# Performance work log

Measured on AMD Instinct MI355X. Metric: run time of the kernel, lower is better.

The kernel has to match this reference:

```python
import functools
import jax, jax.numpy as jnp
from jax import lax

D_MODEL = 2048
BATCH = 4
SEQ = 2048
DEPTH = 1
DEC_BATCH = 32
DEC_SEQ = 1
PAST_LEN = 16384

MIX_WIDTH = D_MODEL
ATTN_WIDTH = MIX_WIDTH // 2
GMLP_WIDTH = MIX_WIDTH - ATTN_WIDTH
HEAD_DIM = 64
N_HEADS = ATTN_WIDTH // HEAD_DIM
N_KV_HEADS = 4
GQA_GROUP = N_HEADS // N_KV_HEADS
KV_WIDTH = N_KV_HEADS * HEAD_DIM
WINDOW = 128
ROPE_THETA = 500000.0
ROPE_DIM = HEAD_DIM // 4
CHUNK = 128
GMLP_GROUP_DIM = 128
N_GMLP_GROUPS = GMLP_WIDTH // GMLP_GROUP_DIM
D_FF = ((8 * D_MODEL // 3 + 127) // 128) * 128
N_SUB = 3
ALPHA = (2.0 * DEPTH) ** 0.25
BETA = (8.0 * DEPTH) ** -0.25
LN_EPS = 1e-5
Q_END = ATTN_WIDTH
K_END = Q_END + KV_WIDTH
V_END = K_END + KV_WIDTH
U_END = V_END + GMLP_WIDTH
IN_WIDTH = U_END + GMLP_WIDTH


def layer_norm(x, g, b):
    xf = x.astype(jnp.float32)
    mu = xf.mean(-1, keepdims=True)
    var = jnp.square(xf - mu).mean(-1, keepdims=True)
    return ((xf - mu) * lax.rsqrt(var + LN_EPS) * g + b).astype(x.dtype)


def rms_norm(x, g):
    xf = x.astype(jnp.float32)
    return (xf * lax.rsqrt(jnp.square(xf).mean(-1, keepdims=True) + LN_EPS) * g).astype(x.dtype)


def partial_rope(x, pos):
    half = ROPE_DIM // 2
    inv = ROPE_THETA ** (-(jnp.arange(half, dtype=jnp.float32) * 2.0) / ROPE_DIM)
    ang = pos.astype(jnp.float32)[:, None] * inv[None, :]
    cos = jnp.cos(ang)[None, :, None, :]
    sin = jnp.sin(ang)[None, :, None, :]
    xr = x[..., :ROPE_DIM].astype(jnp.float32)
    x1, x2 = xr[..., :half], xr[..., half:]
    rot = jnp.concatenate([x1 * cos - x2 * sin, x2 * cos + x1 * sin], -1).astype(x.dtype)
    return jnp.concatenate([rot, x[..., ROPE_DIM:]], -1)


def sink_attention(q, k, v, mask, sinks):
    s = jnp.einsum('...qkgd,...ckd->...kgqc', q.astype(jnp.float32), k.astype(jnp.float32)) * (HEAD_DIM ** -0.5)
    s = jnp.where(mask, s, -jnp.inf)
    sink = sinks.astype(jnp.float32).reshape(N_KV_HEADS, GQA_GROUP, 1, 1)
    m = jnp.maximum(s.max(-1, keepdims=True), sink)
    p = jnp.exp(s - m)
    w = p / (p.sum(-1, keepdims=True) + jnp.exp(sink - m))
    return jnp.einsum('...kgqc,...ckd->...qkgd', w.astype(v.dtype), v)


def spatial_mix(vn, w_s, b_s):
    t = vn.shape[-3]
    w = jnp.where(jnp.tril(jnp.ones((t, t), dtype=bool)), w_s[:, :t, :t], 0.0).astype(vn.dtype)
    mix = jnp.einsum('gij,...jgd->...igd', w, vn)
    return mix + b_s[:, :t].T[:, :, None].astype(vn.dtype)


def gmlp_branch(pu, pv, gn_g, gn_b, w_s, b_s):
    u = jax.nn.gelu(pu)
    v = jax.nn.gelu(pv)
    grp = v.shape[:-1] + (N_GMLP_GROUPS, GMLP_GROUP_DIM)
    vn = layer_norm(v.reshape(grp), gn_g.reshape(N_GMLP_GROUPS, GMLP_GROUP_DIM), gn_b.reshape(N_GMLP_GROUPS, GMLP_GROUP_DIM))
    gated = u.reshape(grp) * spatial_mix(vn, w_s, b_s)
    return gated.reshape(u.shape), vn.reshape(v.shape)


def split_projection(p):
    return p[..., :Q_END], p[..., Q_END:K_END], p[..., K_END:V_END], p[..., V_END:U_END], p[..., U_END:IN_WIDTH]


def mix_output(attn, gm, out_g, w_o):
    merged = jnp.concatenate([rms_norm(attn, out_g[:ATTN_WIDTH]), rms_norm(gm, out_g[ATTN_WIDTH:])], -1)
    return merged @ w_o


def mixer_prompt(h, w_in, sinks, gn_g, gn_b, w_s, b_s, out_g, w_o):
    b, s, _ = h.shape
    q, k, v, pu, pv = split_projection(h @ w_in)
    pos = jnp.arange(s)
    q = partial_rope(q.reshape(b, s, N_HEADS, HEAD_DIM), pos)
    k = partial_rope(k.reshape(b, s, N_KV_HEADS, HEAD_DIM), pos)
    v = v.reshape(b, s, N_KV_HEADS, HEAD_DIM)
    nb = s // WINDOW
    qb = q.reshape(b, nb, WINDOW, N_KV_HEADS, GQA_GROUP, HEAD_DIM)

    def band_keys(t):
        prev = jnp.concatenate([jnp.zeros_like(t[:, :WINDOW]), t[:, :-WINDOW]], 1)
        return jnp.concatenate([prev.reshape(b, nb, WINDOW, N_KV_HEADS, HEAD_DIM),
                                t.reshape(b, nb, WINDOW, N_KV_HEADS, HEAD_DIM)], 2)

    kb, vb = band_keys(k), band_keys(v)
    qi = jnp.arange(WINDOW)[:, None]
    ci = jnp.arange(2 * WINDOW)[None, :]
    rel = WINDOW + qi - ci
    band = (rel >= 0) & (rel < WINDOW)
    valid = band[None] & ((jnp.arange(nb)[:, None, None] > 0) | (ci >= WINDOW)[None])
    attn = sink_attention(qb, kb, vb, valid[:, None, None], sinks).reshape(b, s, ATTN_WIDTH)
    nc = s // CHUNK
    gm, _ = gmlp_branch(pu.reshape(b, nc, CHUNK, GMLP_WIDTH), pv.reshape(b, nc, CHUNK, GMLP_WIDTH), gn_g, gn_b, w_s, b_s)
    gm = gm.reshape(b, s, GMLP_WIDTH)
    buf = min(WINDOW, s)
    return mix_output(attn, gm, out_g, w_o), (k[:, s - buf:], v[:, s - buf:])


def mixer_sample(h, cache_k, cache_v, w_in, sinks, gn_g, gn_b, w_s, b_s, out_g, w_o):
    b, t, _ = h.shape
    buf = cache_k.shape[1]
    q, k, v, pu, pv = split_projection(h @ w_in)
    pos = PAST_LEN + jnp.arange(t)
    q = partial_rope(q.reshape(b, t, N_HEADS, HEAD_DIM), pos)
    k = partial_rope(k.reshape(b, t, N_KV_HEADS, HEAD_DIM), pos)
    v = v.reshape(b, t, N_KV_HEADS, HEAD_DIM)
    k_all = jnp.concatenate([cache_k.astype(k.dtype), k], 1)
    v_all = jnp.concatenate([cache_v.astype(v.dtype), v], 1)
    kpos = PAST_LEN - buf + jnp.arange(buf + t)
    rel = pos[:, None] - kpos[None, :]
    mask = (rel >= 0) & (rel < WINDOW)
    attn = sink_attention(q.reshape(b, t, N_KV_HEADS, GQA_GROUP, HEAD_DIM), k_all, v_all, mask[None, None], sinks)
    attn = attn.reshape(b, t, ATTN_WIDTH)
    gm, vn = gmlp_branch(pu, pv, gn_g, gn_b, w_s, b_s)
    return mix_output(attn, gm, out_g, w_o), (k_all[:, t:], v_all[:, t:], vn)


def swiglu(h, w_up, w_down):
    up = h @ w_up
    return (jax.nn.silu(up[..., D_FF:]) * up[..., :D_FF]) @ w_down


def run_layer(x, c, mixer, w_ada, b_ada, ln_g, ln_b, w_up, w_down):
    mod = (jax.nn.silu(c) @ w_ada + b_ada).reshape(c.shape[0], N_SUB, 3, D_MODEL)
    shift, scale, gate = mod[:, :, 0, None], mod[:, :, 1, None], mod[:, :, 2, None]

    def modulate(t, i):
        return t * (1.0 + scale[:, i]) + shift[:, i]

    x = layer_norm(ALPHA * x + 0.5 * gate[:, 0] * swiglu(modulate(x, 0), w_up[0], w_down[0]), ln_g[0], ln_b[0])
    mixed, states = mixer(modulate(x, 1))
    x = layer_norm(ALPHA * x + gate[:, 1] * mixed, ln_g[1], ln_b[1])
    x = layer_norm(ALPHA * x + 0.5 * gate[:, 2] * swiglu(modulate(x, 2), w_up[1], w_down[1]), ln_g[2], ln_b[2])
    return x, states


def setup_inputs(seed: int = 0) -> dict:
    key = jax.random.key(seed)
    ks = jax.random.split(key, 22)
    buf = min(WINDOW, PAST_LEN)

    def nrm(k, shape, scale=1.0):
        return scale * jax.random.normal(k, shape, jnp.float32)

    return {
        "x_prompt": nrm(ks[0], (BATCH, SEQ, D_MODEL)),
        "x_sample": nrm(ks[1], (DEC_BATCH, DEC_SEQ, D_MODEL)),
        "cache_k_win": nrm(ks[2], (DEPTH, DEC_BATCH, buf, N_KV_HEADS, HEAD_DIM)),
        "cache_v_win": nrm(ks[3], (DEPTH, DEC_BATCH, buf, N_KV_HEADS, HEAD_DIM)),
        "c_prompt": nrm(ks[4], (BATCH, D_MODEL)),
        "c_sample": nrm(ks[5], (DEC_BATCH, D_MODEL)),
        "w_ada": nrm(ks[6], (DEPTH, D_MODEL, N_SUB * 3 * D_MODEL), 0.5 * D_MODEL ** -0.5),
        "b_ada": nrm(ks[7], (DEPTH, N_SUB * 3 * D_MODEL), 0.02),
        "ln_g": 1.0 + nrm(ks[8], (DEPTH, N_SUB, D_MODEL), 0.02),
        "ln_b": nrm(ks[9], (DEPTH, N_SUB, D_MODEL), 0.02),
        "w_ffn_up": nrm(ks[10], (DEPTH, 2, D_MODEL, 2 * D_FF), D_MODEL ** -0.5),
        "w_ffn_down": nrm(ks[11], (DEPTH, 2, D_FF, D_MODEL), BETA * D_FF ** -0.5),
        "w_in": nrm(ks[12], (DEPTH, D_MODEL, IN_WIDTH), D_MODEL ** -0.5),
        "attn_sinks": nrm(ks[13], (DEPTH, N_HEADS), 0.5),
        "gmlp_norm_g": 1.0 + nrm(ks[14], (DEPTH, GMLP_WIDTH), 0.02),
        "gmlp_norm_b": nrm(ks[15], (DEPTH, GMLP_WIDTH), 0.02),
        "w_spatial": nrm(ks[16], (DEPTH, N_GMLP_GROUPS, CHUNK, CHUNK), CHUNK ** -0.5),
        "b_spatial": 1.0 + nrm(ks[17], (DEPTH, N_GMLP_GROUPS, CHUNK), 0.02),
        "out_norm_g": 1.0 + nrm(ks[18], (DEPTH, MIX_WIDTH), 0.02),
        "w_o": nrm(ks[19], (DEPTH, MIX_WIDTH, D_MODEL), BETA * MIX_WIDTH ** -0.5),
    }


def reference(x_prompt, x_sample, cache_k_win, cache_v_win, c_prompt, c_sample, w_ada, b_ada, ln_g, ln_b,
              w_ffn_up, w_ffn_down, w_in, attn_sinks, gmlp_norm_g, gmlp_norm_b, w_spatial, b_spatial,
              out_norm_g, w_o):
    yp, ys = x_prompt, x_sample
    kp, vp, kss, vss, gvs = [], [], [], [], []
    for l in range(DEPTH):
        mix_w = (w_in[l], attn_sinks[l], gmlp_norm_g[l], gmlp_norm_b[l], w_spatial[l], b_spatial[l], out_norm_g[l], w_o[l])
        common = (w_ada[l], b_ada[l], ln_g[l], ln_b[l], w_ffn_up[l], w_ffn_down[l])
        yp, (k_new, v_new) = run_layer(yp, c_prompt, functools.partial(mixer_prompt, w_in=mix_w[0], sinks=mix_w[1], gn_g=mix_w[2], gn_b=mix_w[3], w_s=mix_w[4], b_s=mix_w[5], out_g=mix_w[6], w_o=mix_w[7]), *common)
        ys, (k_s, v_s, gv_s) = run_layer(ys, c_sample, functools.partial(mixer_sample, cache_k=cache_k_win[l], cache_v=cache_v_win[l], w_in=mix_w[0], sinks=mix_w[1], gn_g=mix_w[2], gn_b=mix_w[3], w_s=mix_w[4], b_s=mix_w[5], out_g=mix_w[6], w_o=mix_w[7]), *common)
        kp.append(k_new)
        vp.append(v_new)
        kss.append(k_s)
        vss.append(v_s)
        gvs.append(gv_s)
    return (yp, ys, jnp.stack(kp), jnp.stack(vp), jnp.stack(kss), jnp.stack(vss), jnp.stack(gvs))
```

## Files before the change

### kernel.hip

```cpp
#include <hip/hip_runtime.h>
#include <hip/hip_cooperative_groups.h>
#include <cstdio>
#include <cstdint>
namespace cg = cooperative_groups;
#ifndef DUP_P0
#define DUP_P0 0
#endif
#ifndef DUP_UP
#define DUP_UP 0
#endif
#ifndef DUP_DN
#define DUP_DN 0
#endif
#ifndef DUP_MIX
#define DUP_MIX 0
#endif
#ifndef DUP_IN
#define DUP_IN 0
#endif
#ifndef DUP_WO
#define DUP_WO 0
#endif
#ifndef DUP_ROW
#define DUP_ROW 0
// ... 690 lines not shown
    }
}
__device__ __forceinline__ void merge_phase(KArgsPtr a, int tid) {
    const unsigned lane = tid & 63; const int gw = blockIdx.x * 8 + __builtin_amdgcn_readfirstlane(tid >> 6), NGW = gridDim.x * 8;
    const bf16_t* MIX = (const bf16_t*)(a->ws + WS_MIX); const float* SS = (const float*)(a->ws + WS_SS); unsigned char* H8 = a->ws + WS_H8;
    const float* og = a->in[18];
    for (int r0 = gw; r0 < MP; r0 += 4 * NGW) {
        u32x4 mv[4][4]; float sv[4];
#pragma unroll
        for (int q = 0; q < 4; ++q) { const int row = r0 + q * NGW; if (row < MP) {
            sv[q] = (lane < 24) ? SS[(size_t)row * 24 + lane] : 0.f;
            const u32x4* mr = (const u32x4*)(MIX + (size_t)row * DM);
#pragma unroll
            for (int j = 0; j < 4; ++j) mv[q][j] = mr[64u * j + lane]; } }
#pragma unroll
        for (int q = 0; q < 4; ++q) { const int row = r0 + q * NGW; if (row < MP) {
            float sa = (lane < 16) ? sv[q] : 0.f, sg = (lane >= 16) ? sv[q] : 0.f;
            sa = wave_sum(sa); sg = wave_sum(sg);
            const float ra = 1.f / sqrtf(sa * (1.f / 1024.f) + LN_EPS), rg = 1.f / sqrtf(sg * (1.f / 1024.f) + LN_EPS);
            u32x2* ho = (u32x2*)(H8 + (size_t)row * DM);
#pragma unroll
            for (int j = 0; j < 4; ++j) {
                const unsigned c = 64u * j + lane; const u32x4 m = mv[q][j]; const float r = (j < 2) ? ra : rg;
                const f32x4 g0 = *(const f32x4*)(og + 8 * c), g1 = *(const f32x4*)(og + 8 * c + 4);
                u32x2 o;
                o.x = pk4_fp8(bflo(m.x) * r * g0[0], bfhi(m.x) * r * g0[1], bflo(m.y) * r * g0[2], bfhi(m.y) * r * g0[3]);
                o.y = pk4_fp8(bflo(m.z) * r * g1[0], bfhi(m.z) * r * g1[1], bflo(m.w) * r * g1[2], bfhi(m.w) * r * g1[3]);
                ho[c] = o;
            } } }
    }
    const int w = __builtin_amdgcn_readfirstlane(tid >> 6);
    for (int t = blockIdx.x; t < NS; t += gridDim.x) {
        const int row = MP + t;
        const float sv = (lane < 24) ? SS[(size_t)row * 24 + lane] : 0.f;
        const float sa = wave_sum(lane < 16 ? sv : 0.f), sg = wave_sum(lane >= 16 ? sv : 0.f);
        const float ra = 1.f / sqrtf(sa * (1.f / 1024.f) + LN_EPS), rg = 1.f / sqrtf(sg * (1.f / 1024.f) + LN_EPS);
        if (lane < 32) {
            const unsigned c = 32u * w + lane;
            const u32x4 m = ((const u32x4*)(MIX + (size_t)row * DM))[c]; const float r = (c < 128u) ? ra : rg;
            const f32x4 g0 = *(const f32x4*)(og + 8 * c), g1 = *(const f32x4*)(og + 8 * c + 4);
            u32x2 o;
            o.x = pk4_fp8(bflo(m.x) * r * g0[0], bfhi(m.x) * r * g0[1], bflo(m.y) * r * g0[2], bfhi(m.y) * r * g0[3]);
            o.y = pk4_fp8(bflo(m.z) * r * g1[0], bfhi(m.z) * r * g1[1], bflo(m.w) * r * g1[2], bfhi(m.w) * r * g1[3]);
            ((u32x2*)(H8 + (size_t)row * DM))[c] = o;
        }
    }
}
template <bool FP8  >
__device__ __forceinline__ void small_part(LAS unsigned char* lds, int tid, const void* Av, const void* Btv, int K, float* PART) {
    const int w = __builtin_amdgcn_readfirstlane(tid >> 6), lane = tid & 63, S = K / 16;
    LAS float* part = (LAS float*)lds;
    for (int it = blockIdx.x; it < 256; it += gridDim.x) {
        const int n0 = 32 * (it & 63), kq = it >> 6, sl = kq * 8 + w;
        const int s0 = (sl * S) >> 5, s1 = ((sl + 1) * S) >> 5;
        f32x16 acc;
#pragma unroll
        for (int i = 0; i < 16; ++i) acc[i] = 0.f;
        if constexpr (FP8) {
            const unsigned char* ap = (const unsigned char*)Av + (size_t)(lane & 31) * K + 8 * (lane >> 5);
            const unsigned char* bp = (const unsigned char*)Btv + (size_t)(n0 + (lane & 31)) * K + 8 * (lane >> 5);
            long af[11], bfr[11];
#pragma unroll
            for (int i = 0; i < 11; ++i) { const int st = (s0 + i < s1) ? s0 + i : s0; af[i] = *(const long*)(ap + 16 * st); bfr[i] = *(const long*)(bp + 16 * st); }
#pragma unroll
            for (int i = 0; i < 11; ++i) if (s0 + i < s1) acc = __builtin_amdgcn_mfma_f32_32x32x16_fp8_fp8(af[i], bfr[i], acc, 0, 0, 0);
        } else {
            const bf16_t* ap = (const bf16_t*)Av + (size_t)(lane & 31) * K + 8 * (lane >> 5);
            const bf16_t* bp = (const bf16_t*)Btv + (size_t)(n0 + (lane & 31)) * K + 8 * (lane >> 5);
            bf16x8 af[11], bfr[11];
#pragma unroll
            for (int i = 0; i < 11; ++i) { const int st = (s0 + i < s1) ? s0 + i : s0; af[i] = *(const bf16x8*)(ap + 16 * st); bfr[i] = *(const bf16x8*)(bp + 16 * st); }
#pragma unroll
            for (int i = 0; i < 11; ++i) if (s0 + i < s1) acc = __builtin_amdgcn_mfma_f32_32x32x16_bf16(af[i], bfr[i], acc, 0, 0, 0);
        }
#pragma unroll
        for (int rg = 0; rg < 16; ++rg) { const int i = 8 * (rg >> 2) + 4 * (lane >> 5) + (rg & 3); part[w * 1024 + i * 32 + (lane & 31)] = acc[rg]; }
        __syncthreads();
        for (int e = tid; e < 1024; e += 512) {
            const int t = e >> 5, n = e & 31; float sm = 0.f;
#pragma unroll
            for (int ww = 0; ww < 8; ++ww) sm += part[ww * 1024 + e];
            PART[(size_t)(kq * 32 + t) * DM + n0 + n] = sm;
        }
        __syncthreads();
    }
}
struct AttnRegs { u32x4 kv[4], vv[4]; bf16x8 qf[2]; };
__device__ __forceinline__ void attn_load(KArgsPtr a, int item, int tid, AttnRegs& R) {
    const int h = item & 15, nb = (item >> 4) & 15, b = item >> 8, kvh = h >> 2;
    const bf16_t* Q = (const bf16_t*)(a->ws + WS_Q); const bf16_t* Kb = (const bf16_t*)(a->ws + WS_K); const bf16_t* Vb = (const bf16_t*)(a->ws + WS_V);
    const int w = __builtin_amdgcn_readfirstlane(tid >> 6), lane = tid & 63, fr = lane & 15, fq = lane >> 4;
    const unsigned qrow = b * SEQ + nb * 128 + 16 * w + fr;
#pragma unroll
    for (int ks = 0; ks < 2; ++ks) R.qf[ks] = *(const bf16x8*)(Q + qrow * 1024u + h * 64 + ks * 32 + 8 * fq);
    const int rowk0 = b * SEQ + (nb - 1) * 128;
#pragma unroll
    for (int i = 0; i < 4; ++i) {
        const int ch = tid + 512 * i, c = ch >> 3, part = ch & 7;
        R.kv[i] = (u32x4){0u, 0u, 0u, 0u}; R.vv[i] = (u32x4){0u, 0u, 0u, 0u};
        if (nb > 0 || c >= 128) { const unsigned off = (unsigned)(rowk0 + c) * 256u + kvh * 64 + part * 8; R.kv[i] = *(const u32x4*)(Kb + off); R.vv[i] = *(const u32x4*)(Vb + off); }
    }
}
__device__ __forceinline__ void attn_stage(LAS unsigned char* lds, int tid, const AttnRegs& R) {
    LAS bf16_t* Kl = (LAS bf16_t*)lds; LAS bf16_t* Vl = Kl + 256 * 72;
#pragma unroll
    for (int i = 0; i < 4; ++i) { const int ch = tid + 512 * i, c = ch >> 3, part = ch & 7; *(LAS u32x4*)(Kl + c * 72 + part * 8) = R.kv[i]; *(LAS u32x4*)(Vl + c * 72 + part * 8) = R.vv[i]; }
}
__device__ __forceinline__ void attn_compute(KArgsPtr a, LAS unsigned char* lds, int item, int tid, const bf16x8 (&qf)[2]) {
    const int h = item & 15, nb = (item >> 4) & 15, b = item >> 8;
    bf16_t* MIX = (bf16_t*)(a->ws + WS_MIX); float* SS = (float*)(a->ws + WS_SS);
    LAS bf16_t* Kl = (LAS bf16_t*)lds; LAS bf16_t* Vl = Kl + 256 * 72;
    const int w = __builtin_amdgcn_readfirstlane(tid >> 6), lane = tid & 63, fr = lane & 15, fq = lane >> 4;
    const size_t qrow = (size_t)b * SEQ + nb * 128 + 16 * w + fr;
    f32x4 s[9];
#pragma unroll
    for (int t = 0; t < 9; ++t) {
        s[t] = (f32x4){0.f, 0.f, 0.f, 0.f};
#pragma unroll
        for (int ks = 0; ks < 2; ++ks) { const bf16x8 kf = *(const LAS bf16x8*)(Kl + (16 * (w + t) + fr) * 72 + ks * 32 + 8 * fq); s[t] = MFMA16(kf, qf[ks], s[t]); }
    }
    const float sink = a->in[13][h];
    float mx = sink;
#pragma unroll
    for (int t = 0; t < 9; ++t)
#pragma unroll
        for (int rg = 0; rg < 4; ++rg) {
            bool valid = (nb > 0) || (w + t >= 8);
            if (t == 0) valid = valid && (4 * fq + rg > fr);
            if (t == 8) valid = valid && (4 * fq + rg <= fr);
            const float v = valid ? s[t][rg] : -INFINITY; s[t][rg] = v; mx = fmaxf(mx, v);
        }
    mx = fmaxf(mx, __shfl_xor(mx, 16)); mx = fmaxf(mx, __shfl_xor(mx, 32));
    float sum = 0.f;
#pragma unroll
    for (int t = 0; t < 9; ++t)
#pragma unroll
        for (int rg = 0; rg < 4; ++rg) { const float p = __expf(s[t][rg] - mx); s[t][rg] = p; sum += p; }
    sum += __shfl_xor(sum, 16); sum += __shfl_xor(sum, 32);
    const float inv = 1.f / (sum + __expf(sink - mx));
    f32x4 o[4];
#pragma unroll
    for (int dt = 0; dt < 4; ++dt) o[dt] = (f32x4){0.f, 0.f, 0.f, 0.f};
#pragma unroll
    for (int st = 0; st < 5; ++st) {
        u32x4 pw; pw.x = pk2(s[2 * st][0], s[2 * st][1]); pw.y = pk2(s[2 * st][2], s[2 * st][3]);
        if (st < 4) { pw.z = pk2(s[2 * st + 1][0], s[2 * st + 1][1]); pw.w = pk2(s[2 * st + 1][2], s[2 * st + 1][3]); } else { pw.z = 0u; pw.w = 0u; }
        const bf16x8 pf = __builtin_bit_cast(bf16x8, pw);
        const int ca = 16 * (w + 2 * st) + 4 * fq, cb = ca + 16;
#pragma unroll
        for (int dt = 0; dt < 4; ++dt) {
            const LAS bf16_t* vp = Vl + 16 * dt + fr;
            u32x4 vw;
            vw.x = (unsigned)vp[(ca + 0) * 72] | ((unsigned)vp[(ca + 1) * 72] << 16); vw.y = (unsigned)vp[(ca + 2) * 72] | ((unsigned)vp[(ca + 3) * 72] << 16);
            if (st < 4) { vw.z = (unsigned)vp[(cb + 0) * 72] | ((unsigned)vp[(cb + 1) * 72] << 16); vw.w = (unsigned)vp[(cb + 2) * 72] | ((unsigned)vp[(cb + 3) * 72] << 16); } else { vw.z = 0u; vw.w = 0u; }
            o[dt] = MFMA16(__builtin_bit_cast(bf16x8, vw), pf, o[dt]);
        }
    }
    float ssq = 0.f;
#pragma unroll
    for (int dt = 0; dt < 4; ++dt) {
        const f32x4 v = o[dt] * inv; ssq += (v[0] * v[0] + v[1] * v[1]) + (v[2] * v[2] + v[3] * v[3]);
        const f32x4 vg = v * *(const f32x4*)(a->in[18] + h * 64 + 16 * dt + 4 * fq) * MIX_SCALE;
        *(unsigned*)(a->ws + WS_H8 + qrow * DM + h * 64 + 16 * dt + 4 * fq) = pk4_fp8(vg[0], vg[1], vg[2], vg[3]);
    }
    ssq += __shfl_xor(ssq, 16); ssq += __shfl_xor(ssq, 32);
    if (fq == 0) SS[qrow * 24 + h] = ssq;
}
__device__ __forceinline__ void gmlp_item(KArgsPtr a, LAS unsigned char* lds, int item, int tid) {
    const int g = item & 7, ch = (item >> 3) & 15, b = item >> 7; const size_t r0 = (size_t)b * SEQ + ch * 128;
    const bf16_t* GV = (const bf16_t*)(a->ws + WS_GV); const bf16_t* U = (const bf16_t*)(a->ws + WS_U);
    bf16_t* MIX = (bf16_t*)(a->ws + WS_MIX); float* SS = (float*)(a->ws + WS_SS);
    LAS bf16_t* vT = (LAS bf16_t*)lds;
    const int w = __builtin_amdgcn_readfirstlane(tid >> 6), lane = tid & 63, fr = lane & 15, fq = lane >> 4;
    const int irow = 16 * w + fr;
    const int nks = (16 * w + 15) / 32 + 1;
    const float* Wrow = a->in[16] + ((size_t)g * 128 + irow) * 128;
    f32x4 wq[4][2];
#pragma unroll
    for (int ks = 0; ks < 4; ++ks) if (ks < nks) { wq[ks][0] = *(const f32x4*)(Wrow + ks * 32 + 8 * fq); wq[ks][1] = *(const f32x4*)(Wrow + ks * 32 + 8 * fq + 4); }
    const size_t row = r0 + irow;
    u32x2 uw[8];
#pragma unroll
    for (int ct = 0; ct < 8; ++ct) uw[ct] = *(const u32x2*)(U + row * 1024 + g * 128 + 16 * ct + 4 * fq);
    const float bsp = a->in[17][g * 128 + irow];
    {
        const int p = tid >> 2, qd = tid & 3;
        const u32x4* src = (const u32x4*)(GV + (r0 + p) * 1024 + g * 128 + 32 * qd);
        float x[32];
#pragma unroll
        for (int i = 0; i < 4; ++i) { const u32x4 rw = src[i];
            x[8 * i + 0] = bflo(rw.x); x[8 * i + 1] = bfhi(rw.x); x[8 * i + 2] = bflo(rw.y); x[8 * i + 3] = bfhi(rw.y);
            x[8 * i + 4] = bflo(rw.z); x[8 * i + 5] = bfhi(rw.z); x[8 * i + 6] = bflo(rw.w); x[8 * i + 7] = bfhi(rw.w); }
        float s = 0.f;
#pragma unroll
        for (int i = 0; i < 32; ++i) s += x[i];
        s += __shfl_xor(s, 1); s += __shfl_xor(s, 2);
        const float mean = s * (1.f / 128.f); float q = 0.f;
#pragma unroll
        for (int i = 0; i < 32; ++i) { x[i] -= mean; q += x[i] * x[i]; }
        q += __shfl_xor(q, 1); q += __shfl_xor(q, 2);
        const float rstd = 1.f / sqrtf(q * (1.f / 128.f) + LN_EPS);
        const float* gg = a->in[14] + g * 128 + 32 * qd; const float* gb = a->in[15] + g * 128 + 32 * qd;
#pragma unroll
        for (int i = 0; i < 32; i += 2) {
            const unsigned pr = pk2(x[i] * rstd * gg[i] + gb[i], x[i + 1] * rstd * gg[i + 1] + gb[i + 1]);
            vT[(32 * qd + i) * 136 + p] = (bf16_t)(pr & 0xffffu); vT[(32 * qd + i + 1) * 136 + p] = (bf16_t)(pr >> 16);
        }
    }
    __syncthreads();
    f32x4 acc[8];
#pragma unroll
    for (int ct = 0; ct < 8; ++ct) acc[ct] = (f32x4){0.f, 0.f, 0.f, 0.f};
#pragma unroll
    for (int ks = 0; ks < 4; ++ks) if (ks < nks) {
        const int j0 = ks * 32 + 8 * fq;
        const f32x4 w0 = wq[ks][0], w1 = wq[ks][1];
        const bf16x8 wf = pack8(j0 + 0 <= irow ? w0[0] : 0.f, j0 + 1 <= irow ? w0[1] : 0.f, j0 + 2 <= irow ? w0[2] : 0.f, j0 + 3 <= irow ? w0[3] : 0.f,
                                j0 + 4 <= irow ? w1[0] : 0.f, j0 + 5 <= irow ? w1[1] : 0.f, j0 + 6 <= irow ? w1[2] : 0.f, j0 + 7 <= irow ? w1[3] : 0.f);
#pragma unroll
        for (int ct = 0; ct < 8; ++ct) { const bf16x8 vf = *(const LAS bf16x8*)(vT + (16 * ct + fr) * 136 + ks * 32 + 8 * fq); acc[ct] = MFMA16(vf, wf, acc[ct]); }
    }
    float ssq = 0.f;
#pragma unroll
    for (int ct = 0; ct < 8; ++ct) {
        const float o0 = bflo(uw[ct].x) * (acc[ct][0] + bsp), o1 = bfhi(uw[ct].x) * (acc[ct][1] + bsp), o2 = bflo(uw[ct].y) * (acc[ct][2] + bsp), o3 = bfhi(uw[ct].y) * (acc[ct][3] + bsp);
        ssq += (o0 * o0 + o1 * o1) + (o2 * o2 + o3 * o3);
        const f32x4 og = *(const f32x4*)(a->in[18] + 1024 + g * 128 + 16 * ct + 4 * fq) * MIX_SCALE;
        *(unsigned*)(a->ws + WS_H8 + row * DM + 1024 + g * 128 + 16 * ct + 4 * fq) = pk4_fp8(o0 * og[0], o1 * og[1], o2 * og[2], o3 * og[3]);
    }
    ssq += __shfl_xor(ssq, 16); ssq += __shfl_xor(ssq, 32);
    if (fq == 0) SS[row * 24 + 16 + g] = ssq;
    __syncthreads();
}
__device__ __forceinline__ void sattn_wave(KArgsPtr a, LAS float* wl, int si, int lane) {
    const int bs = si >> 4, h = si & 15, kvh = h >> 2; const size_t row = MP + bs;
    const bf16_t* Q = (const bf16_t*)(a->ws + WS_Q); const bf16_t* Kb = (const bf16_t*)(a->ws + WS_K); const bf16_t* Vb = (const bf16_t*)(a->ws + WS_V);
    bf16_t* MIX = (bf16_t*)(a->ws + WS_MIX); float* SS = (float*)(a->ws + WS_SS);
    LAS float* ql = wl; LAS float* pl = wl + 64;
    const float qv = bf2f(Q[row * 1024 + h * 64 + lane]);
    ql[lane] = qv;
    const float dotnew = wave_sum(qv * bf2f(Kb[row * 256 + kvh * 64 + lane]));
    const float* ck = a->in[2] + (size_t)bs * 128 * 256 + kvh * 64; const float* cv = a->in[3] + (size_t)bs * 128 * 256 + kvh * 64;
    const int j0 = lane + 1, j1 = (lane + 65 < 128) ? (lane + 65) : 127;
    float s0 = 0.f, s1 = 0.f;
#pragma unroll
    for (int hf = 0; hf < 2; ++hf) {
        f32x4 k0[8], k1[8];
#pragma unroll
        for (int d4 = 0; d4 < 8; ++d4) { k0[d4] = *(const f32x4*)(ck + (size_t)j0 * 256 + 32 * hf + 4 * d4); k1[d4] = *(const f32x4*)(ck + (size_t)j1 * 256 + 32 * hf + 4 * d4); }
#pragma unroll
        for (int d4 = 0; d4 < 8; ++d4) {
            const f32x4 qq = *(const LAS f32x4*)(ql + 32 * hf + 4 * d4);
            s0 += (qq[0] * k0[d4][0] + qq[1] * k0[d4][1]) + (qq[2] * k0[d4][2] + qq[3] * k0[d4][3]);
            s1 += (qq[0] * k1[d4][0] + qq[1] * k1[d4][1]) + (qq[2] * k1[d4][2] + qq[3] * k1[d4][3]);
        }
    }
    if (lane == 63) s1 = dotnew;
    const float sink = a->in[13][h];
    const float mx = fmaxf(wave_max(fmaxf(s0, s1)), sink);
    const float p0 = __expf(s0 - mx), p1 = __expf(s1 - mx);
    const float denom = wave_sum(p0 + p1) + __expf(sink - mx);
    pl[lane] = p0; pl[lane + 64] = p1;
    float o = 0.f;
    const float vnew = bf2f(Vb[row * 256 + kvh * 64 + lane]);
    for (int jb = 0; jb < 128; jb += 32) {
        float vv[32];
#pragma unroll
        for (int u = 0; u < 32; ++u) { const int j = jb + u; vv[u] = cv[(size_t)(j < 127 ? j + 1 : 127) * 256 + lane]; }
#pragma unroll
        for (int u = 0; u < 32; ++u) { const int j = jb + u; o += pl[j] * (j < 127 ? vv[u] : vnew); }
    }
    o = o / denom;
    *(unsigned char*)(a->ws + WS_H8 + row * DM + h * 64 + lane) = (unsigned char)(pk4_fp8(o * a->in[18][h * 64 + lane] * MIX_SCALE, 0.f, 0.f, 0.f) & 0xffu);
    const float ss = wave_sum(o * o);
    if (lane == 0) SS[row * 24 + h] = ss;
}
__device__ __forceinline__ void sgmlp_wave(KArgsPtr a, int bs, int lane) {
    const size_t row = MP + bs;
    const bf16_t* GV = (const bf16_t*)(a->ws + WS_GV); const bf16_t* U = (const bf16_t*)(a->ws + WS_U);
    bf16_t* MIX = (bf16_t*)(a->ws + WS_MIX); float* SS = (float*)(a->ws + WS_SS);
    unsigned gwv[8], uwv[8]; float gn0[8], gn1[8], gb0[8], gb1[8], wsv[8], bsv[8], og0[8], og1[8];
#pragma unroll
    for (int g = 0; g < 8; ++g) {
        const int c = g * 128 + 2 * lane;
        gwv[g] = *(const unsigned*)(GV + row * 1024 + c); uwv[g] = *(const unsigned*)(U + row * 1024 + c);
        gn0[g] = a->in[14][c]; gn1[g] = a->in[14][c + 1]; gb0[g] = a->in[15][c]; gb1[g] = a->in[15][c + 1];
        wsv[g] = a->in[16][(size_t)g * 128 * 128]; bsv[g] = a->in[17][g * 128];
    }
#pragma unroll
    for (int g = 0; g < 8; ++g) {
        const int c = g * 128 + 2 * lane;
        float x0 = bflo(gwv[g]), x1 = bfhi(gwv[g]);
        const float mean = wave_sum(x0 + x1) * (1.f / 128.f); x0 -= mean; x1 -= mean;
        const float rstd = 1.f / sqrtf(wave_sum(x0 * x0 + x1 * x1) * (1.f / 128.f) + LN_EPS);
        const float v0 = x0 * rstd * gn0[g] + gb0[g], v1 = x1 * rstd * gn1[g] + gb1[g];
        a->out[OFF_GVS + (size_t)bs * 1024 + c] = v0; a->out[OFF_GVS + (size_t)bs * 1024 + c + 1] = v1;
        const float o0 = bflo(uwv[g]) * (wsv[g] * v0 + bsv[g]), o1 = bfhi(uwv[g]) * (wsv[g] * v1 + bsv[g]);
        *(unsigned short*)(a->ws + WS_H8 + row * DM + 1024 + c) = (unsigned short)(pk4_fp8(o0 * a->in[18][1024 + c] * MIX_SCALE, o1 * a->in[18][1024 + c + 1] * MIX_SCALE, 0.f, 0.f) & 0xffffu);
        const float ss = wave_sum(o0 * o0 + o1 * o1);
        if (lane == 0) SS[row * 24 + 16 + g] = ss;
    }
}
__device__ __forceinline__ void mix_phase(KArgsPtr a, LAS unsigned char* lds, int tid) {
    const int NA = 1024, NG = 512, NSA = 64, NSG = 4, NTOT = NA + NG + NSA + NSG;
    const int w = __builtin_amdgcn_readfirstlane(tid >> 6), lane = tid & 63;
    int it = blockIdx.x;
    {
        AttnRegs R, Rn;
        if (it < NA) attn_load(a, it, tid, R);
        while (it < NA) {
            attn_stage(lds, tid, R);
            __syncthreads();
            const int itn = it + gridDim.x;
            if (itn < NA) attn_load(a, itn, tid, Rn);
            attn_compute(a, lds, it, tid, R.qf);
            __syncthreads();
            R = Rn; it = itn;
        }
    }
    for (; it < NTOT; it += gridDim.x) {
        if (it < NA + NG) gmlp_item(a, lds, it - NA, tid);
        else if (it < NA + NG + NSA) sattn_wave(a, (LAS float*)(lds + w * 1024), (it - NA - NG) * 8 + w, lane);
        else sgmlp_wave(a, (it - NA - NG - NSA) * 8 + w, lane);
    }
}

#define XB_TMO      128
#define XB_XCNT(j)  (256  + 64 * (j))
#define XB_XSUB(j)  (1280 + 64 * (j))
#define XB_XGEN(j)  (2304 + 64 * (j))
#define XB_TOP      3328
#define XB_TOPGEN   3392
#define XCD_BAR_WORDS 3456
#define XB_SPIN_CAP (1u << 18)

__device__ __forceinline__ unsigned xb_ld(unsigned* p)              { return __hip_atomic_load(p, __ATOMIC_RELAXED, __HIP_MEMORY_SCOPE_AGENT); }
__device__ __forceinline__ unsigned xb_add(unsigned* p, unsigned v) { return __hip_atomic_fetch_add(p, v, __ATOMIC_RELAXED, __HIP_MEMORY_SCOPE_AGENT); }
__device__ __forceinline__ unsigned xb_xcc_id() { return (unsigned)__builtin_amdgcn_s_getreg((3 << 11) | 20) & 0xFu; }
#define XB_SPIN(cond, bar) do { unsigned _sp = 0; while (cond) { __builtin_amdgcn_s_sleep(1); \
    if ((++_sp & 255u) == 0u) { if (xb_ld(&(bar)[XB_TMO])) break; if (_sp > XB_SPIN_CAP) { atomicAdd(&(bar)[XB_TMO], 1u); break; } } } } while (0)

struct XcdBarrier {
    unsigned* bar; unsigned x;
    volatile LAS unsigned* st;
};

__device__ __forceinline__ XcdBarrier xcd_barrier_post(unsigned* bar, volatile LAS unsigned* st) {
    XcdBarrier b; b.bar = bar; b.x = xb_xcc_id(); b.st = st;
    if (threadIdx.x == 0) (void)xb_add(&bar[XB_XCNT(b.x)], 1u);
    return b;
}
__device__ __forceinline__ void xcd_barrier_complete(unsigned* bar, unsigned x, unsigned& nloc, unsigned& nx) {
    const unsigned G = gridDim.x * gridDim.y * gridDim.z;
    unsigned sum, cnt, mine, sp = 0u;
    for (;;) {
        sum = 0u; cnt = 0u; mine = 0u;
#pragma unroll
        for (unsigned j = 0; j < 16; ++j) { const unsigned c = xb_ld(&bar[XB_XCNT(j)]); sum += c; cnt += (c > 0u) ? 1u : 0u; mine = (j == x) ? c : mine; }
        if (sum == G) break;
        __builtin_amdgcn_s_sleep(1);
        if ((++sp & 255u) == 0u) { if (xb_ld(&bar[XB_TMO])) break; if (sp > XB_SPIN_CAP) { atomicAdd(&bar[XB_TMO], 1u); break; } }
    }
    nloc = mine > 0u ? mine : 1u; nx = cnt > 0u ? cnt : 1u;
}

__device__ __forceinline__ void xcd_barrier(const XcdBarrier& b) {
    asm volatile("s_waitcnt vmcnt(0)" ::: "memory");
    __syncthreads();
    if (threadIdx.x == 0) {
        unsigned* bar = b.bar;
        __builtin_amdgcn_s_waitcnt(0);
        unsigned nloc = b.st[0], nx = b.st[1];
        if (nloc == 0u) { xcd_barrier_complete(bar, b.x, nloc, nx); b.st[0] = nloc; b.st[1] = nx; }
        const unsigned old = xb_add(&bar[XB_XSUB(b.x)], 1u);
        const unsigned gen = old / nloc;
        if (old + 1u == (gen + 1u) * nloc) {
            __builtin_amdgcn_fence(__ATOMIC_RELEASE, "agent");
            asm volatile("s_waitcnt vmcnt(0)" ::: "memory");
            const unsigned og = xb_add(&bar[XB_TOP], 1u);
            const unsigned tg = og / nx;
            if (og + 1u == (tg + 1u) * nx) xb_add(&bar[XB_TOPGEN], 1u);
            else XB_SPIN(xb_ld(&bar[XB_TOPGEN]) == tg, bar);
            __builtin_amdgcn_fence(__ATOMIC_ACQUIRE, "agent");
            xb_add(&bar[XB_XGEN(b.x)], 1u);
            asm volatile("s_waitcnt vmcnt(0)" ::: "memory");
        } else {
            XB_SPIN(xb_ld(&bar[XB_XGEN(b.x)]) == gen, bar);
            __builtin_amdgcn_fence(__ATOMIC_ACQUIRE, "agent");
            asm volatile("s_waitcnt vmcnt(0)" ::: "memory");
        }
    }
    __syncthreads();
}

__device__ __forceinline__ int fresh_tid() { int t = threadIdx.x; asm volatile("" : "+v"(t)); return t; }
__device__ __forceinline__ KArgsPtr load_args() { KArgsPtr p = (KArgsPtr)__builtin_amdgcn_kernarg_segment_ptr(); asm volatile("" : "+s"(p)); return p; }
#define LA load_args()
__global__ void __launch_bounds__(512, 2) fwd(Args kernarg_only) {
    extern __shared__ __attribute__((aligned(16))) unsigned char lds_raw[];
    LAS unsigned char* lds = (LAS unsigned char*)lds_raw;
    cg::grid_group grid = cg::this_grid();
    volatile LAS unsigned* MISC = (volatile LAS unsigned*)(lds + 131072 + 320);
    if (threadIdx.x < 32) MISC[threadIdx.x] = 0u;
    __syncthreads();
    XcdBarrier xbar = xcd_barrier_post((unsigned*)(LA->ws + WS_CTL) + 4096, MISC + 8);
    if (gridDim.x == 0x7fffffffu) grid.sync();
#define GRID_SYNC() xcd_barrier(xbar)
    const int G = gridDim.x, c = blockIdx.x;
#define tid fresh_tid()
#define mod ((float*)(LA->ws + WS_MOD))
#define WUP ((bf16_t*)(LA->ws + WS_WUP))
#define WDN ((bf16_t*)(LA->ws + WS_WDN))
#define WIN ((bf16_t*)(LA->ws + WS_WIN))
#define WO ((bf16_t*)(LA->ws + WS_WO))
#define H ((bf16_t*)(LA->ws + WS_H))
#define ACT ((bf16_t*)(LA->ws + WS_ACT))
#define Y ((bf16_t*)(LA->ws + WS_Y))
#define PARTP ((float*)(LA->ws + WS_PART))
#define X1 ((bf16_t*)(LA->ws + WS_X1))

#ifndef NO_P0
    for (int rep = 0; rep <= DUP_P0; ++rep) { p0_phase(LA, lds, tid, rep); if (rep < DUP_P0) GRID_SYNC(); }
#endif
    GRID_SYNC();
#ifndef NO_ROW
    h0_phase(LA, tid);
#if DUP_ROW
    GRID_SYNC();
    h0_phase(LA, tid);
#endif
#endif
    GRID_SYNC();
#define UP_PHASE(l) { pg8::Gemm g{(const bf16_t*)(LA->ws + WS_H8), (const bf16_t*)(LA->ws + WS_WUP + (size_t)(l) * WUP_ELEMS), MPAD, NUP, DM / 2}; pg8::StaticOrder S; S.init(MPAD, NUP, G, c); EpiSwiGLU E{LA->ws + WS_ACT}; \
      pg8::gemm_phase<EpiSwiGLU, pg8::StaticOrder, true, true, true>(lds, g, S, E);       \
      { const int rem = ((MPAD / 256) * (NUP / 256)) % G; if (rem != 0 && c >= rem) tr_deferred(LA, lds, tid, 2 * I_UP + (l) * I_DN, I_DN, c - rem, G - rem); else if (rem == 0) tr_deferred(LA, lds, tid, 2 * I_UP + (l) * I_DN, I_DN, c, G); } }
#define DOWN_PHASE(l, sub, xres, XB, LNI) { pg8::Gemm g{(const bf16_t*)(LA->ws + WS_ACT), (const bf16_t*)(LA->ws + WS_WDN + (size_t)(l) * WDN8_BYTES), MP, DM, DFFP / 2}; pg8::StaticOrder S; S.init(MP, DM, G, c); \
      EpiResid<XB> E{xres, Y, mod + (sub) * 6144 + 4096, LA->in[8] + (LNI) * DM, LA->in[9] + (LNI) * DM, (const float*)(LA->ws + WS_STATS)}; \
      small_part<true>(lds, tid, LA->ws + WS_ACT + (size_t)MP * DFFP, LA->ws + WS_WDN + (size_t)(l) * WDN8_BYTES, DFFP, PARTP); \
      pg8::gemm_phase<EpiResid<XB>, pg8::StaticOrder, true, true, true>(lds, g, S, E); }
#ifndef NO_UP
    UP_PHASE(0)
#if DUP_UP
    GRID_SYNC();
    UP_PHASE(0)
#endif
#endif
    GRID_SYNC();
#ifndef NO_DN
    DOWN_PHASE(0, 0, LA->in[0], 0, 0)
#if DUP_DN
    GRID_SYNC();
    DOWN_PHASE(0, 0, LA->in[0], 0, 0)
#endif
#endif
    GRID_SYNC();
#ifndef NO_ROW
    ln_phase(LA, lds, tid, 0, false, 1);
#if DUP_ROW
    GRID_SYNC();
    ln_phase(LA, lds, tid, 0, false, 1);
#endif
#endif
    GRID_SYNC();
    { pg8::Gemm g{H, WIN, MPAD, INW, DM}; pg8::StaticOrder S; S.init(MPAD, INW, G, c);
      EpiInProj E{(bf16_t*)(LA->ws + WS_Q), (bf16_t*)(LA->ws + WS_K), (bf16_t*)(LA->ws + WS_V), (bf16_t*)(LA->ws + WS_U), (bf16_t*)(LA->ws + WS_GV), (const float*)(LA->ws + WS_ROPE), LA->out};

#ifndef NO_IN
      pg8::gemm_phase<EpiInProj, pg8::StaticOrder, true, true>(lds, g, S, E);
#endif
      { const int rem = ((MPAD / 256) * (INW / 256)) % G; const int bi_ = rem != 0 ? c - rem : c, nb_ = rem != 0 ? G - rem : G;
        if (rem == 0 || c >= rem) { tr_deferred(LA, lds, tid, 2 * I_UP + 2 * I_DN + I_IN, I_WO, bi_, nb_); tr_deferred(LA, lds, tid, 2 * I_UP - N_UP1_DEF, N_UP1_DEF, bi_, nb_); } }
    }
    GRID_SYNC();
#ifndef NO_MIX
    mix_phase(LA, lds, tid);
#if DUP_MIX
    GRID_SYNC();
    mix_phase(LA, lds, tid);
#endif
#endif
    GRID_SYNC();
#ifndef NO_WO
    { pg8::Gemm g{(const bf16_t*)(LA->ws + WS_H8), (const bf16_t*)(LA->ws + WS_WO), MP, DM, DM / 2}; pg8::StaticOrder S; S.init(MP, DM, G, c);
      LAS float* rs = (LAS float*)(lds + 131072 + 1024);
      rs_table(LA, rs, S, tid);
      EpiResidMix E{Y, mod + 1 * 6144 + 4096, rs, LA->in[8], LA->in[9], (const float*)(LA->ws + WS_STATS)};
      small_part<true>(lds, tid, LA->ws + WS_H8 + (size_t)MP * DM, LA->ws + WS_WO, DM, PARTP);
      pg8::gemm_phase<EpiResidMix, pg8::StaticOrder, true, true, true>(lds, g, S, E); }
#endif
    GRID_SYNC();
#ifndef NO_ROW
    ln_phase(LA, lds, tid, 1, false, 2);
#endif
    GRID_SYNC();
#ifndef NO_UP
    UP_PHASE(1)
#if DUP_UP
    GRID_SYNC();
    UP_PHASE(1)
#endif
#endif
    GRID_SYNC();
#ifndef NO_DN
    DOWN_PHASE(1, 2, nullptr, 2, 1)
#if DUP_DN
    GRID_SYNC();
    DOWN_PHASE(1, 2, nullptr, 2, 1)
#endif
#endif
    GRID_SYNC();
#ifndef DUP_SYNC
#define DUP_SYNC 0
#endif
    for (int i = 0; i < DUP_SYNC; ++i) GRID_SYNC();
    ln_phase(LA, lds, tid, 2, true, 0);
#if DUP_ROW
    GRID_SYNC();
    ln_phase(LA, lds, tid, 2, true, 0);
#endif
#undef tid
#undef mod
#undef WUP
#undef WDN
#undef WIN
#undef WO
#undef H
#undef ACT
#undef Y
#undef X1
}

extern "C" void kernel_launch(void* const* d_in, const int* in_sizes, int n_in, void* d_out, int out_size, void* d_ws, size_t ws_size, hipStream_t stream) {
    static int grid = 0;
    if (grid == 0) {
        if (n_in != 20 || ws_size < WS_END) { fprintf(stderr, "kernel_launch: unexpected n_in %d / ws %zu\n", n_in, ws_size); grid = -1; return; }
        int dev = 0, cus = 0, per_cu = 0;
        if (hipGetDevice(&dev) != hipSuccess || hipDeviceGetAttribute(&cus, hipDeviceAttributeMultiprocessorCount, dev) != hipSuccess) { grid = -1; return; }
        if (hipFuncSetAttribute((const void*)fwd, hipFuncAttributeMaxDynamicSharedMemorySize, LDS_BYTES) != hipSuccess) { fprintf(stderr, "kernel_launch: hipFuncSetAttribute failed\n"); grid = -1; return; }
        if (hipOccupancyMaxActiveBlocksPerMultiprocessor(&per_cu, (const void*)fwd, 512, LDS_BYTES) != hipSuccess || per_cu < 1) { fprintf(stderr, "kernel_launch: occupancy query says %d\n", per_cu); }
        (void)hipGetLastError();
        grid = cus;
    }
    if (grid < 0) return;
    (void)hipMemsetAsync((char*)d_ws + WS_CTL, 0, 65536, stream);
    Args a{};
    for (int i = 0; i < 20; ++i) a.in[i] = (const float*)d_in[i];
    a.out = (float*)d_out; a.ws = (unsigned char*)d_ws;
    void* args[] = {&a};
    hipError_t e = hipLaunchCooperativeKernel((const void*)fwd, dim3(grid), dim3(512), args, LDS_BYTES, stream);
    if (e != hipSuccess) fprintf(stderr, "kernel_launch: cooperative launch failed: %s (grid %d)\n", hipGetErrorString(e), grid);
}
```

Measured before the change: 946.0 us.

## Share staged K/V tile across the four query heads of each KV group

Attention work items are regrouped so one block handles all four query heads that share a KV head in a 128-query block. K/V is loaded and staged into LDS once and then reused for four attention computes, with the extra heads' Q fragments loaded directly into registers. This replaces the previous cross-item prefetch pipeline, cutting redundant K/V global loads and LDS staging by about four times. In exchange there are fewer, larger work items (256 instead of 1024), which can cause load imbalance across blocks. Register pressure also rises from the extra Q fragments.

Result: no change. 941.7 us (-0.5%).

```diff
diff --git a/kernel.hip b/kernel.hip
--- a/kernel.hip
+++ b/kernel.hip
@@ -1016,26 +1016,32 @@
     }
 }
 __device__ __forceinline__ void mix_phase(KArgsPtr a, LAS unsigned char* lds, int tid) {
-    const int NA = 1024, NG = 512, NSA = 64, NSG = 4, NTOT = NA + NG + NSA + NSG;
-    const int w = __builtin_amdgcn_readfirstlane(tid >> 6), lane = tid & 63;
-    int it = blockIdx.x;
-    {
-        AttnRegs R, Rn;
-        if (it < NA) attn_load(a, it, tid, R);
-        while (it < NA) {
-            attn_stage(lds, tid, R);
-            __syncthreads();
-            const int itn = it + gridDim.x;
-            if (itn < NA) attn_load(a, itn, tid, Rn);
-            attn_compute(a, lds, it, tid, R.qf);
-            __syncthreads();
-            R = Rn; it = itn;
-        }
-    }
-    for (; it < NTOT; it += gridDim.x) {
-        if (it < NA + NG) gmlp_item(a, lds, it - NA, tid);
-        else if (it < NA + NG + NSA) sattn_wave(a, (LAS float*)(lds + w * 1024), (it - NA - NG) * 8 + w, lane);
-        else sgmlp_wave(a, (it - NA - NG - NSA) * 8 + w, lane);
+    const int NA4 = 256, NG = 512, NSA = 64, NSG = 4, NREST = NG + NSA + NSG;
+    const int w = __builtin_amdgcn_readfirstlane(tid >> 6), lane = tid & 63, fr = lane & 15, fq = lane >> 4;
+    for (int j = blockIdx.x; j < NA4; j += gridDim.x) {
+        const int kvh = j & 3, nb = (j >> 2) & 15, bb = j >> 6;
+        const int item0 = (bb << 8) | (nb << 4) | (4 * kvh);
+        AttnRegs R; attn_load(a, item0, tid, R);
+        bf16x8 qx[3][2];
+        {
+            const bf16_t* Q = (const bf16_t*)(a->ws + WS_Q);
+            const unsigned qrow = bb * SEQ + nb * 128 + 16 * w + fr;
+#pragma unroll
+            for (int hh = 0; hh < 3; ++hh)
+#pragma unroll
+                for (int ks = 0; ks < 2; ++ks) qx[hh][ks] = *(const bf16x8*)(Q + qrow * 1024u + (4 * kvh + 1 + hh) * 64 + ks * 32 + 8 * fq);
+        }
+        attn_stage(lds, tid, R);
+        __syncthreads();
+        attn_compute(a, lds, item0, tid, R.qf);
+#pragma unroll
+        for (int hh = 0; hh < 3; ++hh) attn_compute(a, lds, item0 + 1 + hh, tid, qx[hh]);
+        __syncthreads();
+    }
+    for (int it = blockIdx.x; it < NREST; it += gridDim.x) {
+        if (it < NG) gmlp_item(a, lds, it, tid);
+        else if (it < NG + NSA) sattn_wave(a, (LAS float*)(lds + w * 1024), (it - NG) * 8 + w, lane);
+        else sgmlp_wave(a, (it - NG - NSA) * 8 + w, lane);
     }
 }
 
```
